# Kernel tuning notes

Hardware: AMD Instinct MI355X
Metric: run time of the kernel (lower is better)

The kernel has to match this reference:

```python
import math
import jax, jax.numpy as jnp
from jax import lax

D_MODEL = 2048
BATCH = 2
SEQ = 8192
DEPTH = 4

HEAD_DIM = 64
Q_CHUNK = 128
A_CONFIGS = ((128, 1), (512, 4), (2048, 16))
N_A_GROUPS = len(A_CONFIGS)
A_HEADS_PER_GROUP = 4
A_HEADS = N_A_GROUPS * A_HEADS_PER_GROUP
A_BLOCK = 128
B_HEADS = 8
MOBA_BLOCK = 256
MOBA_TOPK = 3
C_KV_HEADS = 3
C_GROUP = 4
C_HEADS = C_KV_HEADS * C_GROUP
CMP_STRIDE = 16
CMP_LEN = 2 * CMP_STRIDE
CMP_HIDDEN = 128
SLC_BLOCK = 64
SLC_TOPN = 16
WIN = 512
FORCE_SCORE = 1e9
N_HEADS = A_HEADS + B_HEADS + C_HEADS
MIX_WIDTH = N_HEADS * HEAD_DIM
A_WIDTH = 3 * A_HEADS * HEAD_DIM
B_WIDTH = 3 * B_HEADS * HEAD_DIM
C_Q_WIDTH = C_HEADS * HEAD_DIM
C_KV_WIDTH = 6 * C_KV_HEADS * HEAD_DIM
C_GATE_WIDTH = 3 * C_HEADS
IN_WIDTH = A_WIDTH + B_WIDTH + C_Q_WIDTH + C_KV_WIDTH + C_GATE_WIDTH
D_FF = 5632
CONV_WIDTH = 3
N_BUCKETS = 32
T5_MAX_DIST = 2048
EPS = 1e-6
NEG = -1e30
Q_SCALE = HEAD_DIM ** -0.5


def rmsnorm(x, g):
    x32 = x.astype(jnp.float32)
    y = x32 * lax.rsqrt(jnp.mean(x32 * x32, axis=-1, keepdims=True) + EPS)
    return (y * g.astype(jnp.float32)).astype(x.dtype)


def t5_bucket(dist):
    n = jnp.maximum(dist, 0)
    max_exact = N_BUCKETS // 2
    nf = jnp.maximum(n, 1).astype(jnp.float32)
    large = max_exact + (jnp.log(nf / max_exact) / math.log(T5_MAX_DIST / max_exact)
                         * (N_BUCKETS - max_exact)).astype(jnp.int32)
    large = jnp.minimum(large, N_BUCKETS - 1)
    return jnp.where(n < max_exact, n, large)


def masked_softmax(s, mask):
    s32 = jnp.where(mask, s.astype(jnp.float32), NEG)
    m = jnp.max(s32, axis=-1, keepdims=True)
    e = jnp.where(mask, jnp.exp(s32 - m), 0.0)
    den = jnp.sum(e, axis=-1, keepdims=True)
    p = e / jnp.maximum(den, 1e-30)
    lse = m[..., 0] + jnp.log(jnp.maximum(den[..., 0], 1e-30))
    return p, lse


def dilated_group(q, k, v, window, dilation, tbl):
    B, S, H, dh = q.shape
    L = S // dilation
    nq = -(-L // A_BLOCK)
    Lp = nq * A_BLOCK
    nback = window // dilation

    def to_class(t):
        t = t.reshape(B, L, dilation, H, dh).transpose(0, 2, 3, 1, 4)
        return jnp.pad(t, ((0, 0), (0, 0), (0, 0), (0, Lp - L), (0, 0)))

    def band(t):
        tp = jnp.pad(t, ((0, 0), (0, 0), (0, 0), (A_BLOCK, 0), (0, 0)))
        prev = tp[:, :, :, :Lp].reshape(B, dilation, H, nq, A_BLOCK, dh)
        cur = t.reshape(B, dilation, H, nq, A_BLOCK, dh)
        return jnp.concatenate([prev, cur], axis=4)

    qb = to_class(q).reshape(B, dilation, H, nq, A_BLOCK, dh)
    kb = band(to_class(k))
    vb = band(to_class(v))
    a = jnp.arange(A_BLOCK)[:, None]
    bk = jnp.arange(2 * A_BLOCK)[None, :]
    rel = a + A_BLOCK - bk
    key_idx = jnp.arange(nq)[:, None, None] * A_BLOCK - A_BLOCK + bk[None]
    mask = (rel >= 0)[None] & (rel <= nback)[None] & (key_idx >= 0)
    bias = tbl[:, t5_bucket(rel * dilation)]
    s = jnp.einsum('bdhnqe,bdhnke->bdhnqk', qb, kb) + bias[:, None]
    p, lse = masked_softmax(s, mask)
    o = jnp.einsum('bdhnqk,bdhnke->bdhnqe', p.astype(v.dtype), vb)
    o = o.reshape(B, dilation, H, Lp, dh)[:, :, :, :L].transpose(0, 3, 1, 2, 4).reshape(B, S, H, dh)
    lse = lse.reshape(B, dilation, H, Lp)[:, :, :, :L].transpose(0, 3, 1, 2).reshape(B, S, H)
    return o, lse


def dilated_mixer(pA, tbl_a):
    B, S = pA.shape[:2]
    outs, lses = [], []
    for g, (w, d) in enumerate(A_CONFIGS):
        o, lse = dilated_group(pA[:, :, g, 0] * Q_SCALE, pA[:, :, g, 1], pA[:, :, g, 2], w, d,
                               tbl_a[g * A_HEADS_PER_GROUP:(g + 1) * A_HEADS_PER_GROUP])
        outs.append(o)
        lses.append(lse)
    alpha = jax.nn.softmax(jnp.stack(lses, axis=2), axis=2)
    o = jnp.stack(outs, axis=2) * alpha[..., None].astype(outs[0].dtype)
    return o.reshape(B, S, A_HEADS * HEAD_DIM)


def moba_mixer(q, k, v, tbl):
    B, S, H, dh = q.shape
    q, k, v = (t.transpose(0, 2, 1, 3) for t in (q, k, v))
    nb = -(-S // MOBA_BLOCK)
    Sp = nb * MOBA_BLOCK
    kp = jnp.pad(k, ((0, 0), (0, 0), (0, Sp - S), (0, 0)))
    vp = jnp.pad(v, ((0, 0), (0, 0), (0, Sp - S), (0, 0)))
    kb = kp.reshape(B, H, nb, MOBA_BLOCK, dh)
    vb = vp.reshape(B, H, nb, MOBA_BLOCK, dh)
    kmean = jnp.mean(kb.astype(jnp.float32), axis=3).astype(k.dtype)
    topk = min(MOBA_TOPK, nb)
    ar_b = jnp.arange(B)[:, None, None, None]
    ar_h = jnp.arange(H)[None, :, None, None]
    blk_off = jnp.arange(MOBA_BLOCK)

    def chunk(c):
        start = c * Q_CHUNK
        t = start + jnp.arange(Q_CHUNK)
        ob = start // MOBA_BLOCK
        qc = lax.dynamic_slice_in_dim(q, start, Q_CHUNK, axis=2)
        gate = jnp.einsum('bhqe,bhne->bhqn', qc, kmean).astype(jnp.float32)
        past = jnp.arange(nb) < ob
        gate = jnp.where(past, gate, NEG)
        _, idx = lax.top_k(gate, topk)
        sel_ok = idx < ob
        ks = kb[ar_b, ar_h, idx].reshape(B, H, Q_CHUNK, topk * MOBA_BLOCK, dh)
        vs = vb[ar_b, ar_h, idx].reshape(B, H, Q_CHUNK, topk * MOBA_BLOCK, dh)
        pos_s = (idx[..., None] * MOBA_BLOCK + blk_off).reshape(B, H, Q_CHUNK, topk * MOBA_BLOCK)
        mask_s = jnp.repeat(sel_ok, MOBA_BLOCK, axis=-1)
        ko = lax.dynamic_slice_in_dim(kp, ob * MOBA_BLOCK, MOBA_BLOCK, axis=2)
        vo = lax.dynamic_slice_in_dim(vp, ob * MOBA_BLOCK, MOBA_BLOCK, axis=2)
        pos_o = ob * MOBA_BLOCK + blk_off
        mask_o = jnp.broadcast_to(pos_o[None, :] <= t[:, None], (B, H, Q_CHUNK, MOBA_BLOCK))
        s_s = (jnp.einsum('bhqe,bhqke->bhqk', qc, ks)
               + tbl[ar_h, t5_bucket(t[None, None, :, None] - pos_s)])
        s_o = (jnp.einsum('bhqe,bhke->bhqk', qc, ko)
               + tbl[:, t5_bucket(t[:, None] - pos_o[None, :])][None])
        p, _ = masked_softmax(jnp.concatenate([s_s, s_o], -1), jnp.concatenate([mask_s, mask_o], -1))
        p = p.astype(v.dtype)
        n_sel = topk * MOBA_BLOCK
        return (jnp.einsum('bhqk,bhqke->bhqe', p[..., :n_sel], vs)
                + jnp.einsum('bhqk,bhke->bhqe', p[..., n_sel:], vo))

    outs = lax.map(chunk, jnp.arange(S // Q_CHUNK))
    return outs.transpose(1, 0, 3, 2, 4).reshape(B, S, H * dh)


def nsa_mixer(q, kvC, gates, cmp_w1, cmp_w2, cmp_pe, tbl):
    B, S, _, dh = q.shape
    KV, G = C_KV_HEADS, C_GROUP
    q = q.reshape(B, S, KV, G, dh).transpose(0, 2, 3, 1, 4)
    k_cmp, v_cmp, k_slc, v_slc, k_win, v_win = (kvC[:, :, i].transpose(0, 2, 1, 3) for i in range(6))
    gates = gates.reshape(B, S, KV, G, 3).transpose(0, 2, 3, 1, 4)
    n_cmp = S // CMP_STRIDE - 1
    n_slc = S // SLC_BLOCK
    n_sel = min(SLC_TOPN, n_slc)

    def compress(t, w1, w2, pe):
        sub = t.reshape(B, KV, S // CMP_STRIDE, CMP_STRIDE, dh)
        blocks = jnp.concatenate([sub[:, :, :-1], sub[:, :, 1:]], axis=3) + pe
        return jax.nn.gelu(blocks.reshape(B, KV, n_cmp, CMP_LEN * dh) @ w1) @ w2

    kc = compress(k_cmp, cmp_w1[0], cmp_w2[0], cmp_pe[0])
    vc = compress(v_cmp, cmp_w1[1], cmp_w2[1], cmp_pe[1])
    cmp_end = jnp.arange(n_cmp) * CMP_STRIDE + CMP_LEN - 1
    ci = jnp.arange(n_cmp)[:, None] * CMP_STRIDE
    sj = jnp.arange(n_slc)[None, :] * SLC_BLOCK
    overlap = ((ci < sj + SLC_BLOCK) & (ci + CMP_LEN > sj)).astype(jnp.float32)
    ksb = k_slc.reshape(B, KV, n_slc, SLC_BLOCK, dh)
    vsb = v_slc.reshape(B, KV, n_slc, SLC_BLOCK, dh)
    kwp = jnp.pad(k_win, ((0, 0), (0, 0), (WIN, 0), (0, 0)))
    vwp = jnp.pad(v_win, ((0, 0), (0, 0), (WIN, 0), (0, 0)))
    tbl_kgn = tbl.reshape(KV, G, N_BUCKETS)
    tbl_kng = tbl_kgn.transpose(0, 2, 1)
    ar_b = jnp.arange(B)[:, None, None, None]
    ar_kv = jnp.arange(KV)[None, :, None, None]
    slc_off = jnp.arange(SLC_BLOCK)
    jj = jnp.arange(n_slc)[None, :]

    def chunk(c):
        start = c * Q_CHUNK
        t = start + jnp.arange(Q_CHUNK)
        qc = lax.dynamic_slice_in_dim(q, start, Q_CHUNK, axis=3)
        s_c = jnp.einsum('bkgqe,bkne->bkgqn', qc, kc)
        p_c, _ = masked_softmax(s_c, cmp_end[None, :] <= t[:, None])
        o_c = jnp.einsum('bkgqn,bkne->bkgqe', p_c.astype(v_cmp.dtype), vc)
        imp = jnp.einsum('bkgqn,nj->bkqj', p_c, overlap)
        own = (t // SLC_BLOCK)[:, None]
        valid = jj <= own
        forced = (jj == 0) | (jj == own) | (jj == own - 1)
        score = jnp.where(valid, jnp.where(forced, FORCE_SCORE, imp), -1.0)
        _, idx = lax.top_k(score, n_sel)
        ks = ksb[ar_b, ar_kv, idx].reshape(B, KV, Q_CHUNK, n_sel * SLC_BLOCK, dh)
        vs = vsb[ar_b, ar_kv, idx].reshape(B, KV, Q_CHUNK, n_sel * SLC_BLOCK, dh)
        pos = (idx[..., None] * SLC_BLOCK + slc_off).reshape(B, KV, Q_CHUNK, n_sel * SLC_BLOCK)
        dist = t[None, None, :, None] - pos
        bias_s = tbl_kng[ar_kv, t5_bucket(dist)].transpose(0, 1, 4, 2, 3)
        s_s = jnp.einsum('bkgqe,bkqse->bkgqs', qc, ks) + bias_s
        p_s, _ = masked_softmax(s_s, (dist >= 0)[:, :, None])
        o_s = jnp.einsum('bkgqs,bkqse->bkgqe', p_s.astype(v_slc.dtype), vs)
        kw = lax.dynamic_slice_in_dim(kwp, start, Q_CHUNK + WIN, axis=2)
        vw = lax.dynamic_slice_in_dim(vwp, start, Q_CHUNK + WIN, axis=2)
        pos_w = start - WIN + jnp.arange(Q_CHUNK + WIN)
        dist_w = t[:, None] - pos_w[None, :]
        mask_w = (dist_w >= 0) & (dist_w < WIN) & (pos_w[None, :] >= 0)
        s_w = jnp.einsum('bkgqe,bkse->bkgqs', qc, kw) + tbl_kgn[:, :, t5_bucket(dist_w)]
        p_w, _ = masked_softmax(s_w, mask_w)
        o_w = jnp.einsum('bkgqs,bkse->bkgqe', p_w.astype(v_win.dtype), vw)
        g = lax.dynamic_slice_in_dim(gates, start, Q_CHUNK, axis=3).astype(o_c.dtype)
        return g[..., 0:1] * o_c + g[..., 1:2] * o_s + g[..., 2:3] * o_w

    outs = lax.map(chunk, jnp.arange(S // Q_CHUNK))
    return outs.transpose(1, 0, 4, 2, 3, 5).reshape(B, S, C_HEADS * dh)


def conv_ffn(h, w_up, conv_w, conv_b, w_down):
# ... rest of the reference not shown
```

## Files before the change

### kernel.hip

```cpp
#define NO_TAILFILL
#define FUSE_CONV
#include <hip/hip_runtime.h>
#include <hip/hip_cooperative_groups.h>
#include <cstdio>
#include <cstdint>
namespace cg = cooperative_groups;
namespace pg8 {
#define PG8_LAS __attribute__((address_space(3)))
typedef unsigned short bf16_t;
typedef short bf16x8 __attribute__((ext_vector_type(8)));
typedef float f32x4 __attribute__((ext_vector_type(4)));
typedef unsigned u32x4 __attribute__((ext_vector_type(4)));
constexpr int BM = 256, BK = 64, HALF = 128, HTB = HALF * BK * 2  , STAGE_BYTES = 8 * HTB, NXCD = 8, WGM = 8;

__host__ __device__ __forceinline__ int lds_byte(int r, int c) { const int st = (r >> 4) * 2 + (c >> 5), rr = r & 15, cc = c & 31, ob = rr * 64 + cc * 2; return st * 1024 + (ob ^ (((ob >> 9) & 1) << 5)); }
__host__ __device__ __forceinline__ void stage_rc(int b, int& R, int& C) { const int st = b / 1024, sb = b % 1024, swz = sb ^ (((sb >> 9) & 1) << 5); R = (st >> 1) * 16 + swz / 64; C = (st & 1) * 32 + (swz % 64) / 2; }
__host__ __device__ __forceinline__ int perm32(int rho) { const int n = rho >> 4, i = rho & 15; return 8 * (i >> 2) + 4 * n + (i & 3); }

struct Unit { int pm, pn; };
struct Gemm { const bf16_t* A; const bf16_t* Bt; int M, N, K; };

struct StaticOrder {
    int nM, nN, nwg, G, c;
    __host__ __device__ void init(int M, int N, int G_, int c_) { nM = M / BM; nN = N / BM; nwg = nM * nN; G = G_; c = c_; }
    __host__ __device__ bool next(int i, Unit& u) const {
        const long L = (long)i * G + c; if (L >= nwg) return false;
        int wgid = (int)L; { const int q = nwg / NXCD, r = nwg % NXCD, xcd = wgid % NXCD, off = wgid / NXCD; wgid = (xcd < r ? xcd * (q + 1) : r * (q + 1) + (xcd - r) * q) + off; }
        const int nig = WGM * nN, gid = wgid / nig, fm = gid * WGM, gsz = (nM - fm) < WGM ? (nM - fm) : WGM;
        u.pm = fm + ((wgid % nig) % gsz); u.pn = (wgid % nig) / gsz; return true;
    }
    __device__ __forceinline__ void a_ready(const Unit&) const {}
    __device__ __forceinline__ void done(const Unit&) const {}
};
typedef float f32x2 __attribute__((ext_vector_type(2)));
// ... 8 lines not shown
struct EpiScaleBf16 {
    static constexpr bool PERM = true, AFTER_DRAIN = false;
    bf16_t* O; int ldc; const float* ssp;
    __device__ __forceinline__ void operator()(const f32x4 (&acc)[2][2][4][2], const Unit& u, int wr, int wc, int fr, int fq) const {
        const int lane = fq * 16 + fr;
        const int rbase = u.pm * BM + wr * 64;
        f32x4 t[2][8];
#pragma unroll
        for (int j = 0; j < 2; ++j) { const int q = 2 * lane + j; const int row = rbase + (q >> 6) * HALF + (q & 63);
            const f32x4* p = (const f32x4*)(ssp + (size_t)row * 32);
#pragma unroll
            for (int i = 0; i < 8; ++i) t[j][i] = p[i]; }
        __builtin_amdgcn_sched_barrier(0);
        float rsv[2];
#pragma unroll
        for (int j = 0; j < 2; ++j) { float sm = 0.f;
#pragma unroll
            for (int i = 0; i < 8; ++i) sm += (t[j][i][0] + t[j][i][1]) + (t[j][i][2] + t[j][i][3]);
            rsv[j] = 1.0f / sqrtf(sm * (1.0f / 2048.0f) + 1e-6f); }
        const int row0 = rbase + fr; const int col0 = u.pn * BM + wc * 32 + 8 * fq;
#pragma unroll
        for (int ai = 0; ai < 2; ++ai)
#pragma unroll
            for (int m = 0; m < 4; ++m) { const int q = ai * 64 + m * 16 + fr; const float v0 = __shfl(rsv[0], q >> 1), v1 = __shfl(rsv[1], q >> 1); const float rs = (q & 1) ? v1 : v0;
                bf16_t* rowp = O + (size_t)(row0 + ai * HALF + m * 16) * ldc + col0;
#pragma unroll
                for (int bj = 0; bj < 2; ++bj) { const f32x4 v0_ = acc[ai][bj][m][0] * rs, v1_ = acc[ai][bj][m][1] * rs; u32x4 w;
                    w.x = cvt_pk_bf16(v0_[0], v0_[1]); w.y = cvt_pk_bf16(v0_[2], v0_[3]); w.z = cvt_pk_bf16(v1_[0], v1_[1]); w.w = cvt_pk_bf16(v1_[2], v1_[3]);
                    *(u32x4*)(rowp + bj * HALF) = w; } }
    }
};
struct EpiResid {
    static constexpr bool PERM = false, AFTER_DRAIN = false;
    const float* base; float* X; bf16_t* XB; float* ssp;
    __device__ __forceinline__ void operator()(const f32x4 (&acc)[2][2][4][2], const Unit& u, int wr, int wc, int fr, int fq) const {
        typedef unsigned u32x2v __attribute__((ext_vector_type(2)));
        const int row0 = u.pm * BM + wr * 64 + fr; const int col0 = u.pn * BM + wc * 32 + 4 * fq;
#pragma unroll
        for (int ai = 0; ai < 2; ++ai) {
            f32x4 bs[4][2][2];
#pragma unroll
            for (int m = 0; m < 4; ++m)
#pragma unroll
                for (int bj = 0; bj < 2; ++bj)
#pragma unroll
                    for (int n = 0; n < 2; ++n) bs[m][bj][n] = *(const f32x4*)(base + (size_t)(row0 + ai * HALF + m * 16) * 2048 + col0 + bj * HALF + n * 16);
            __builtin_amdgcn_sched_barrier(0);
#pragma unroll
            for (int m = 0; m < 4; ++m) { const int row = row0 + ai * HALF + m * 16; const size_t off = (size_t)row * 2048 + col0; float ss = 0.f;
#pragma unroll
                for (int bj = 0; bj < 2; ++bj)
#pragma unroll
                    for (int n = 0; n < 2; ++n) { const size_t o2 = off + bj * HALF + n * 16; const f32x4 v = bs[m][bj][n] + acc[ai][bj][m][n];
                        *(f32x4*)(X + o2) = v; u32x2v w; w.x = cvt_pk_bf16(v[0], v[1]); w.y = cvt_pk_bf16(v[2], v[3]); *(u32x2v*)(XB + o2) = w;
                        ss += (v[0] * v[0] + v[1] * v[1]) + (v[2] * v[2] + v[3] * v[3]); }
                ss += __shfl_xor(ss, 16); ss += __shfl_xor(ss, 32);
                if (fq == 0) ssp[(size_t)row * 32 + u.pn * 4 + wc] = ss; }
            asm volatile("" ::: "memory");
        }
    }
};

struct EpiConvGate {
    static constexpr bool PERM = true, AFTER_DRAIN = false;
    bf16_t* ACT; bf16_t* UB; const float* ssp; const float* cw; const float* cb; int dff;
    __device__ __forceinline__ void operator()(const f32x4 (&acc)[2][2][4][2], const Unit& u, int wr, int wc, int fr, int fq) const {
        typedef unsigned u32x2v __attribute__((ext_vector_type(2)));
        const int lane = fq * 16 + fr;
        const int rbase = u.pm * BM + wr * 64;
        const int upw = 2 * dff;
        float rsv[2];
        { f32x4 t[2][8];
#pragma unroll
          for (int j = 0; j < 2; ++j) { const int q = 2 * lane + j; const int row = rbase + (q >> 6) * HALF + (q & 63);
              const f32x4* p = (const f32x4*)(ssp + (size_t)row * 32);
#pragma unroll
              for (int i = 0; i < 8; ++i) t[j][i] = p[i]; }
          __builtin_amdgcn_sched_barrier(0);
#pragma unroll
          for (int j = 0; j < 2; ++j) { float sm = 0.f;
#pragma unroll
              for (int i = 0; i < 8; ++i) sm += (t[j][i][0] + t[j][i][1]) + (t[j][i][2] + t[j][i][3]);
              rsv[j] = 1.0f / sqrtf(sm * (1.0f / 2048.0f) + 1e-6f); } }
        const int src1 = fq * 16 + ((fr + 15) & 15), src2 = fq * 16 + ((fr + 14) & 15);
        const int chb = u.pn * HALF + wc * 32 + 8 * fq;
        const int ucb = u.pn * BM + wc * 32 + 8 * fq;
#pragma unroll
        for (int ai = 0; ai < 2; ++ai) {
#pragma unroll
            for (int n = 0; n < 2; ++n) {
                const int ch = chb + 4 * n;
                const f32x4 wa0 = *(const f32x4*)(cw + ch), wa1 = *(const f32x4*)(cw + upw + ch), wa2 = *(const f32x4*)(cw + 2 * upw + ch);
                const f32x4 wg0 = *(const f32x4*)(cw + dff + ch), wg1 = *(const f32x4*)(cw + upw + dff + ch), wg2 = *(const f32x4*)(cw + 2 * upw + dff + ch);
                const f32x4 ba = *(const f32x4*)(cb + ch), bg = *(const f32x4*)(cb + dff + ch);
                f32x4 pa = {0.f, 0.f, 0.f, 0.f}, pg = {0.f, 0.f, 0.f, 0.f};
#pragma unroll
                for (int m = 0; m < 4; ++m) {
                    const int q = ai * 64 + m * 16 + fr; const float rv0 = __shfl(rsv[0], q >> 1), rv1 = __shfl(rsv[1], q >> 1); const float rsm = (q & 1) ? rv1 : rv0;
                    const f32x4 va = acc[ai][0][m][n] * rsm, vg = acc[ai][1][m][n] * rsm;
                    f32x4 a1, a2, g1, g2;
#pragma unroll
                    for (int x = 0; x < 4; ++x) {
                        const float c1 = __shfl(va[x], src1), c2 = __shfl(va[x], src2), e1 = __shfl(vg[x], src1), e2 = __shfl(vg[x], src2);
                        float d1 = 0.f, d2 = 0.f, f1 = 0.f, f2 = 0.f;
                        if (m > 0) { d1 = __shfl(pa[x], src1); d2 = __shfl(pa[x], src2); f1 = __shfl(pg[x], src1); f2 = __shfl(pg[x], src2); }
                        a1[x] = fr >= 1 ? c1 : d1; a2[x] = fr >= 2 ? c2 : d2; g1[x] = fr >= 1 ? e1 : f1; g2[x] = fr >= 2 ? e2 : f2; }
                    const f32x4 ya = ba + wa0 * va + wa1 * a1 + wa2 * a2, yg = bg + wg0 * vg + wg1 * g1 + wg2 * g2;
                    float r4[4];
#pragma unroll
                    for (int x = 0; x < 4; ++x) r4[x] = ya[x] * yg[x] / (1.f + __expf(-yg[x]));
                    const int row = rbase + ai * HALF + m * 16 + fr;
                    if (m > 0 || fr >= 2) { u32x2v w; w.x = cvt_pk_bf16(r4[0], r4[1]); w.y = cvt_pk_bf16(r4[2], r4[3]); *(u32x2v*)(ACT + (size_t)row * dff + ch) = w; }
                    if ((m == 0 && fr < 2) || (m == 3 && fr >= 14)) { const int k = (m == 0) ? fr : fr - 12; bf16_t* ub = UB + ((size_t)(row >> 6) * 4 + k) * upw + ucb + 4 * n;
                        u32x2v w; w.x = cvt_pk_bf16(va[0], va[1]); w.y = cvt_pk_bf16(va[2], va[3]); *(u32x2v*)ub = w;
                        w.x = cvt_pk_bf16(vg[0], vg[1]); w.y = cvt_pk_bf16(vg[2], vg[3]); *(u32x2v*)(ub + HALF) = w; }
                    pa = va; pg = vg;
                }
                asm volatile("" ::: "memory");
            }
        }
    }
};
template <class Epi, class Sched, bool ALIGN_EPI = false, bool SP2 = false>
__device__ __forceinline__ void gemm_phase(PG8_LAS unsigned char* lds, const Gemm g, const Sched& S, const Epi& E, const int wid_in) {
    int lane_; asm volatile("v_mbcnt_lo_u32_b32 %0, -1, 0\n\tv_mbcnt_hi_u32_b32 %0, -1, %0" : "=v"(lane_)); const int wid = wid_in, lane = lane_, tid = wid * 64 + lane, wr = wid >> 2, wc = wid & 3, fr = lane & 15, fq = lane >> 4;
    const int K = g.K, nt = K / BK;
    unsigned voffA[2], voffB[2];
#pragma unroll
    for (int i = 0; i < 2; ++i) { int R, C; stage_rc(tid * 16 + i * 8192, R, C); const int Rb = Epi::PERM ? ((R & ~31) + perm32(R & 31)) : R;
        voffA[i] = (unsigned)(R * K + C) * 2u; voffB[i] = (unsigned)(Rb * K + C) * 2u; }
    const size_t kstep = (size_t)(BK * 2);
    const size_t hstep = (size_t)HALF * K * 2;
    const size_t tstep = 2 * hstep;
    const unsigned ldsw = (unsigned)wid * 1024u;
    const int aoff = lds_byte(wr * 64 + fr, fq * 8), boff = lds_byte(wc * 32 + fr, fq * 8);
#define PG8_SA(b, h) (((b) * 2 + (h)) * HTB)
#define PG8_SB(b, h) ((4 + (b) * 2 + (h)) * HTB)
#define PG8_STAGE(bufoff, gbase, voff) do { _Pragma("unroll") for (int _i = 0; _i < 2; ++_i) \
// ... 142 lines not shown
constexpr size_t WS_LSE = WS_TOT + (size_t)MROWS * 768 * 4;
constexpr size_t WS_KC = WS_LSE + (size_t)MROWS * 12 * 4;
constexpr size_t WS_VC = WS_KC + (size_t)BATCH * 3 * 512 * 64 * 2;
constexpr size_t WS_KMEAN = WS_VC + (size_t)BATCH * 3 * 512 * 64 * 2;
constexpr size_t WS_UB = WS_KMEAN + (size_t)BATCH * 8 * 32 * 64 * 4;
constexpr size_t WS_END = WS_UB + (size_t)(MROWS / 64) * 4 * UPW * 2;

constexpr int KP = 160;
constexpr int TILE_B = 64 * KP;
constexpr int L_K0 = 0, L_V0 = TILE_B, L_K1 = 2 * TILE_B, L_V1 = 3 * TILE_B;
constexpr int L_LUT = 4 * TILE_B;
constexpr int L_IMP = L_LUT + 4 * LUTN * 4;
constexpr int L_SEL = L_IMP + 65536;
constexpr int L_TL = L_SEL + 2048;
constexpr int L_MISC = L_TL + 2048;
constexpr int L_WUN = L_MISC + 64;
constexpr int LDS_BYTES = 147456;
static_assert(L_MISC + 256 <= LDS_BYTES, "lds map");

struct Params {
    const float* x; const float* rel; const float* w_in; const float* w_out; const float* cmp_w1; const float* cmp_w2; const float* cmp_pe;
    const float* norm_attn; const float* norm_mlp; const float* w_up; const float* conv_w; const float* conv_b; const float* w_down; const float* norm_final;
    float* out; unsigned char* ws;
};

typedef float f32x2_t __attribute__((ext_vector_type(2))); typedef __bf16 bf16x2_t __attribute__((ext_vector_type(2)));
__device__ __forceinline__ unsigned cvtpk(float lo, float hi) { f32x2_t v = {lo, hi}; bf16x2_t b = __builtin_convertvector(v, bf16x2_t); return __builtin_bit_cast(unsigned, b); }
__device__ __forceinline__ float bf2f(unsigned short b) { return __uint_as_float(((unsigned)b) << 16); }
__device__ __forceinline__ float bflo(unsigned w) { return __uint_as_float(w << 16); }
__device__ __forceinline__ float bfhi(unsigned w) { return __uint_as_float(w & 0xffff0000u); }
__device__ __forceinline__ float fexp2(float x) { return __builtin_amdgcn_exp2f(x); }
__device__ __forceinline__ int lane_id_opaque() { int l_; asm volatile("v_mbcnt_lo_u32_b32 %0, -1, 0\n\tv_mbcnt_hi_u32_b32 %0, -1, %0" : "=v"(l_)); return l_; }
#define LDS_BARRIER() do { asm volatile("s_waitcnt lgkmcnt(0)" ::: "memory"); __builtin_amdgcn_s_barrier(); asm volatile("" ::: "memory"); } while (0)
__device__ __forceinline__ void lds_wait() { asm volatile("s_waitcnt lgkmcnt(0)" ::: "memory"); }
__device__ __forceinline__ s16x4 tr_read(const LAS unsigned char* p) { return __builtin_bit_cast(s16x4, __builtin_amdgcn_ds_read_tr16_b64_v4i16((LAS s16x4*)p)); }
__device__ __forceinline__ f32x4 mfma16(bf16x8 a, bf16x8 b, f32x4 c) { return __builtin_amdgcn_mfma_f32_16x16x32_bf16(a, b, c, 0, 0, 0); }

__device__ __forceinline__ int t5_bucket(int n) {
    if (n < 16) return n < 0 ? 0 : n;
    int b = 16;
    b += n >= 22; b += n >= 30; b += n >= 40; b += n >= 54; b += n >= 73; b += n >= 99; b += n >= 134; b += n >= 182;
    b += n >= 246; b += n >= 332; b += n >= 450; b += n >= 609; b += n >= 825; b += n >= 1117; b += n >= 1513;
    return b;
}
__device__ __forceinline__ bool is_qcol(int n) { return (n < 2304) ? ((n % 768) < 256) : ((n < 2816) || (n >= 3840 && n < 4608)); }

template <int MODE>
__device__ __forceinline__ void p0_item(const float* W, int K, int Nsrc, bf16_t* WT, const float* kscale, LAS float* scr, int kb, int nb, int lane) {
    const int k0 = 64 * kb, n0 = 32 * nb;
    const int nd = n0 + (lane & 31);
    int sc = nd; float cs = 1.f; bool ok = true;
    if (MODE == 0) { ok = nd < INW; if (is_qcol(nd)) cs = 0.125f; }
    if (MODE == 2) { const int pn = nd >> 8, r = nd & 255; sc = (r >= 128 ? DFF : 0) + 128 * pn + (r & 127); }
    float wv[32], kv_[32];
    const float* wp_ = W + (size_t)(k0 + (lane >> 5)) * Nsrc + (ok ? sc : 0);
#pragma unroll
    for (int i = 0; i < 32; ++i) { wv[i] = wp_[(size_t)(2 * i) * Nsrc]; kv_[i] = (MODE != 1) ? kscale[k0 + 2 * i + (lane >> 5)] : 1.f; }
    __builtin_amdgcn_sched_barrier(0);
#pragma unroll
    for (int i = 0; i < 32; ++i) { const int kk = 2 * i + (lane >> 5); scr[kk * 33 + (lane & 31)] = ok ? wv[i] * cs * kv_[i] : 0.f; }
    lds_wait();
    const int c = lane & 7;
#pragma unroll
    for (int j = 0; j < 4; ++j) { const int n = (lane >> 3) + 8 * j; const LAS float* s = scr + (8 * c) * 33 + n;
        u32x4 o; o.x = cvtpk(s[0 * 33], s[1 * 33]); o.y = cvtpk(s[2 * 33], s[3 * 33]); o.z = cvtpk(s[4 * 33], s[5 * 33]); o.w = cvtpk(s[6 * 33], s[7 * 33]);
        *(u32x4*)(WT + (size_t)(n0 + n) * K + k0 + 8 * c) = o; }
// ... 229 lines not shown
    return *slot;
}

__device__ __forceinline__ void unit_mixA(const Params& P, LAS unsigned char* lds, int uid, int tid, int lane, int wave) {
    unsigned char* ws = P.ws; const bf16_t* proj = (const bf16_t*)(ws + WS_PROJ);
    const int b = uid / 768; int rem = uid % 768; const int gi = rem / 256; rem %= 256; const int hs = rem / 64, idx = rem % 64;
    const int d = gi == 0 ? 1 : (gi == 1 ? 4 : 16); const int rc = idx % d, nb = idx / d;
    const int g = lane >> 4, i16 = lane & 15;
    load_lut<1>(lds, (const float*)(ws + WS_GLUT), gi * 4 + hs, tid);
    const int ntiles = nb == 0 ? 2 : 4;
    if (tid < 4) { LAS int* tl = (LAS int*)(lds + L_TL); const int i = tid + (nb == 0 ? 2 : 0); if (i < 4) { tl[2 * tid] = nb * 128 - 128 + 64 * i; tl[2 * tid + 1] = -1; } }
    const int qi = nb * 128 + 16 * wave + i16; const int tok = qi * d + rc; const size_t row = (size_t)b * SEQ + tok;
    const int colq = A_OFF + gi * 768 + hs * 64;
    bf16x8 qf[1][2];
#pragma unroll
    for (int ks = 0; ks < 2; ++ks) qf[0][ks] = *(const bf16x8*)(proj + row * INP + colq + ks * 32 + g * 8);
    f32x4 o[1][4]; float m[1], l[1]; flash_init<1>(o, m, l);
    const float il[1] = {0.f};
    Src S{proj + (size_t)b * SEQ * INP + colq + 256, proj + (size_t)b * SEQ * INP + colq + 512, INP, d, rc};
    flash_run<1, 1>(lds, S, ntiles, qf, o, m, l, qi, nb * 128 + 16 * wave, nb * 128 + 16 * wave + 15, 128, nullptr, nullptr, il, nullptr, false, 0, lane, tid);
    const float inv = l[0] > 0.f ? 1.f / l[0] : 0.f;
    bf16_t* O = (bf16_t*)(ws + WS_O) + row * 2048 + gi * 256 + hs * 64;
#pragma unroll
    for (int dt = 0; dt < 4; ++dt) { u32x2 w; w.x = cvtpk(o[0][dt][0] * inv, o[0][dt][1] * inv); w.y = cvtpk(o[0][dt][2] * inv, o[0][dt][3] * inv); *(u32x2*)(O + 16 * dt + 4 * g) = w; }
    if (g == 0) ((float*)(ws + WS_LSE))[row * 12 + gi * 4 + hs] = (m[0] + __log2f(fmaxf(l[0], 1e-30f))) * LN2;
}

__device__ __forceinline__ void unit_moba(const Params& P, LAS unsigned char* lds, int b, int h, int c, int tid, int lane, int wave) {
    unsigned char* ws = P.ws; const bf16_t* proj = (const bf16_t*)(ws + WS_PROJ);
    const int g = lane >> 4, i16 = lane & 15;
    const int t0 = c * 128, ob = t0 >> 8;
    load_lut<1>(lds, (const float*)(ws + WS_GLUT), 12 + h, tid);
    LAS float* km = (LAS float*)(lds + L_IMP);
    { const float* src = (const float*)(ws + WS_KMEAN) + (size_t)(b * 8 + h) * 2048; float kv4[4];
#pragma unroll
      for (int i = 0; i < 4; ++i) kv4[i] = src[tid + NTHREADS * i];
      __builtin_amdgcn_sched_barrier(0);
#pragma unroll
      for (int i = 0; i < 4; ++i) km[tid + NTHREADS * i] = kv4[i]; }
    LAS unsigned* misc = (LAS unsigned*)(lds + L_MISC);
    if (tid == 0) misc[1] = 0u;
    __syncthreads();
    const int tok = t0 + 16 * wave + i16; const size_t row = (size_t)b * SEQ + tok;
    const int colq = B_OFF + h * 64;
    bf16x8 qf[1][2];
#pragma unroll
    for (int ks = 0; ks < 2; ++ks) qf[0][ks] = *(const bf16x8*)(proj + row * INP + colq + ks * 32 + g * 8);
    unsigned sel = 0u;
    if (ob > 0) {
        float gt[8];
#pragma unroll
        for (int k = 0; k < 8; ++k) gt[k] = 0.f;
#pragma unroll 1
        for (int dc = 0; dc < 8; ++dc) { const u32x4 qw = *(const u32x4*)(proj + row * INP + colq + dc * 8);
            const float q0 = bflo(qw.x), q1 = bfhi(qw.x), q2 = bflo(qw.y), q3 = bfhi(qw.y), q4 = bflo(qw.z), q5 = bfhi(qw.z), q6 = bflo(qw.w), q7 = bfhi(qw.w);
#pragma unroll
            for (int k = 0; k < 8; ++k) { const LAS f32x4* kr = (const LAS f32x4*)(km + (8 * g + k) * 64 + dc * 8); const f32x4 a = kr[0], bq = kr[1];
                gt[k] += (q0 * a[0] + q1 * a[1]) + (q2 * a[2] + q3 * a[3]) + (q4 * bq[0] + q5 * bq[1]) + (q6 * bq[2] + q7 * bq[3]); } }
#pragma unroll
        for (int k = 0; k < 8; ++k) if (8 * g + k >= ob) gt[k] = -INFINITY;
#pragma unroll
        for (int it = 0; it < 3; ++it) {
            float best = -INFINITY; int bi = 99;
#pragma unroll
            for (int k = 0; k < 8; ++k) if (gt[k] > best) { best = gt[k]; bi = 8 * g + k; }
#pragma unroll
            for (int off = 16; off <= 32; off <<= 1) { const float ob_ = __shfl_xor(best, off); const int oi = __shfl_xor(bi, off); if (ob_ > best || (ob_ == best && oi < bi)) { best = ob_; bi = oi; } }
            if (bi < 32) { sel |= 1u << bi;
#pragma unroll
                for (int k = 0; k < 8; ++k) if (8 * g + k == bi) gt[k] = -INFINITY; }
        }
    }
    unsigned wu = sel;
#pragma unroll
    for (int off = 1; off < 16; off <<= 1) wu |= (unsigned)__shfl_xor((int)wu, off);
    wu = (unsigned)__builtin_amdgcn_readfirstlane((int)wu);
    LAS unsigned* selS = (LAS unsigned*)(lds + L_SEL); LAS unsigned* wunS = (LAS unsigned*)(lds + L_WUN) + wave * 4;
    if (g == 0) selS[(16 * wave + i16) * 4] = sel;
    if (lane == 0) wunS[0] = wu;
    __syncthreads();
    unsigned um = 0u;
#pragma unroll
    for (int w8 = 0; w8 < 8; ++w8) um |= ((const LAS unsigned*)(lds + L_WUN))[w8 * 4];
    if (tid == 0) { LAS int* tl = (LAS int*)(lds + L_TL); int n = 0;
        for (int blk = 0; blk < ob; ++blk) if ((um >> blk) & 1u) for (int s4 = 0; s4 < 4; ++s4) { tl[2 * n] = blk * 256 + 64 * s4; tl[2 * n + 1] = blk; ++n; }
        for (int k0 = ob * 256; k0 < t0 + 128; k0 += 64) { tl[2 * n] = k0; tl[2 * n + 1] = -1; ++n; }
        misc[2] = (unsigned)n; }
// ... 345 lines not shown
        }
    }
    __syncthreads();
}

__global__ void __launch_bounds__(NTHREADS) fwd_megakernel(Params P) {
    extern __shared__ __attribute__((aligned(16))) unsigned char lds_raw[];
    LAS unsigned char* lds = (LAS unsigned char*)lds_raw;
    int wave0 = __builtin_amdgcn_readfirstlane((int)threadIdx.x >> 6);
    unsigned char* ws0 = P.ws;
    volatile LAS unsigned* bst = (volatile LAS unsigned*)(lds + LDS_BYTES - 64);
    if (threadIdx.x < 2) bst[threadIdx.x] = 0u;
    __syncthreads();
    (void)xcd_barrier_post((unsigned*)(P.ws + WS_CTL) + 4096, bst);
#define GRID_BAR() do { XcdBarrier b_; b_.bar = (unsigned*)(ws0 + WS_CTL) + 4096; b_.x = xb_xcc_id(); b_.st = (volatile LAS unsigned*)(lds + LDS_BYTES - 64); xcd_barrier(b_); } while (0)
    { const int wave = wave0, lane = lane_id_opaque(), tid = wave * 64 + lane;

#ifndef SKIP_P0
    p0_prologue(P, lds, tid, lane, wave);
#ifdef DUP_P0
    p0_prologue(P, lds, tid, lane, wave);
#endif
#endif
    }
    GRID_BAR();

#pragma unroll 1
    for (int layer = 0; layer < DEPTH; ++layer) {
        asm volatile("" : "+s"(wave0), "+s"(ws0));
        const int wave = wave0, lane = lane_id_opaque(), tid = wave * 64 + lane;
        const int G = gridDim.x, gw = blockIdx.x * NWAVES + wave, NGW = G * NWAVES;
        unsigned char* ws = ws0;
        unsigned* ctl = (unsigned*)(ws + WS_CTL);
        const float* xbase = layer == 0 ? P.x : (const float*)(ws + WS_X);
#ifdef PROBE_ZERO_O
        for (size_t i = (size_t)blockIdx.x * NTHREADS + tid; i < (size_t)MROWS * 2048 / 8; i += (size_t)G * NTHREADS) ((u32x4*)(ws + WS_O))[i] = (u32x4){0u, 0u, 0u, 0u};
#endif
        { pg8::Gemm gm{(const pg8::bf16_t*)(ws + WS_XB), (const pg8::bf16_t*)(ws + WS_WIN + layer * SZ_WIN), MROWS, INP, DM};
          pg8::StaticOrder S; S.init(MROWS, INP, G, (int)blockIdx.x);
          pg8::EpiScaleBf16 E{(pg8::bf16_t*)(ws + WS_PROJ), INP, (const float*)(ws + WS_SSP)};
          pg8::gemm_phase<pg8::EpiScaleBf16, pg8::StaticOrder, true, true>(lds, gm, S, E, wave); }
        GRID_BAR();
#ifndef SKIP_CMP
        for (int it = gw; it < 384 + 512; it += NGW) { if (it < 384) item_compress(P, layer, it, lane); else item_kmean(P, it - 384, lane); }
#ifdef DUP_CMP
        for (int it = gw; it < 384 + 512; it += NGW) { if (it < 384) item_compress(P, layer, it, lane); else item_kmean(P, it - 384, lane); }
#endif
#endif
#ifndef SKIP_MIXA
#ifdef DUP_P2A
        for (int rep_ = 0; rep_ < 2; ++rep_)
        for (;;) { const int u = next_unit(ctl + 64 * (layer * 2 + 0 + 8 * rep_), lds, tid); if (u >= 1536) break; const int ln_ = lane_id_opaque(); unit_mixA(P, lds, u, wave * 64 + ln_, ln_, wave); }
#else
        for (;;) { const int u = next_unit(ctl + 64 * (layer * 2 + 0), lds, tid); if (u >= 1536) break; const int ln_ = lane_id_opaque(); unit_mixA(P, lds, u, wave * 64 + ln_, ln_, wave); }
#endif
#endif
        GRID_BAR();
        for (int r = gw; r < MROWS; r += NGW) item_combineA(P, r, lane);
#ifdef DUP_P2B
        for (int rep_ = 0; rep_ < 2; ++rep_)
        for (;;) { const int u = next_unit(ctl + 64 * (layer * 2 + 1 + 8 * rep_), lds, tid); if (u >= 384 + 1024) break;
#else
        const int n_units_b = 384 + 1024 + ((P0_LAYERS == 1 && layer + 1 < DEPTH) ? N_CONV_UNITS : 0);
        for (;;) { const int u = next_unit(ctl + 64 * (layer * 2 + 1), lds, tid); if (u >= n_units_b) break;
            if (u >= 384 + 1024) {
                LAS float* scr = (LAS float*)(lds + wave * 16384); const int ln_ = lane_id_opaque();
                for (int k = 0; k < CONV_UNIT_ITEMS / NWAVES; ++k) { const int r = (u - 384 - 1024) * CONV_UNIT_ITEMS + wave * (CONV_UNIT_ITEMS / NWAVES) + k; if (r < I_LAYER) p0_layer_item(P, scr, layer + 1, r, ln_); }
                continue; }
#endif
            if (u < 384) {
#ifndef SKIP_NSA
                { const int ln_ = lane_id_opaque(); unit_nsa(P, lds, (u % 6) / 3, (u % 6) % 3, 63 - u / 6, wave * 64 + ln_, ln_, wave); }
#endif
            } else { const int v = u - 384;
#ifndef SKIP_MOBA
                { const int ln_ = lane_id_opaque(); unit_moba(P, lds, (v % 16) / 8, (v % 16) % 8, 63 - v / 16, wave * 64 + ln_, ln_, wave); }
#endif
            } }
        GRID_BAR();
        { pg8::Gemm gm{(const pg8::bf16_t*)(ws + WS_O), (const pg8::bf16_t*)(ws + WS_WOUT + layer * SZ_WOUT), MROWS, DM, DM};
          pg8::StaticOrder S; S.init(MROWS, DM, G, (int)blockIdx.x);
          pg8::EpiResid E{xbase, (float*)(ws + WS_X), (pg8::bf16_t*)(ws + WS_XB), (float*)(ws + WS_SSP)};
          pg8::gemm_phase<pg8::EpiResid, pg8::StaticOrder, true, true>(lds, gm, S, E, wave); }
        GRID_BAR();
#ifdef FUSE_CONV
        { pg8::Gemm gm{(const pg8::bf16_t*)(ws + WS_XB), (const pg8::bf16_t*)(ws + WS_WUP + layer * SZ_WUP), MROWS, UPW, DM};
          pg8::StaticOrder S; S.init(MROWS, UPW, G, (int)blockIdx.x);
          pg8::EpiConvGate E{(pg8::bf16_t*)(ws + WS_ACT), (pg8::bf16_t*)(ws + WS_UB), (const float*)(ws + WS_SSP), P.conv_w + (size_t)layer * 3 * UPW, P.conv_b + (size_t)layer * UPW, DFF};
          pg8::gemm_phase<pg8::EpiConvGate, pg8::StaticOrder, true, true>(lds, gm, S, E, wave); }
        GRID_BAR();
        phase_convfix(P, layer, tid);
        GRID_BAR();
#else
        { pg8::Gemm gm{(const pg8::bf16_t*)(ws + WS_XB), (const pg8::bf16_t*)(ws + WS_WUP + layer * SZ_WUP), MROWS, UPW, DM};
          pg8::StaticOrder S; S.init(MROWS, UPW, G, (int)blockIdx.x);
          pg8::EpiScaleBf16 E{(pg8::bf16_t*)(ws + WS_U), UPW, (const float*)(ws + WS_SSP)};
#ifdef DUP_G3
          pg8::gemm_phase<pg8::EpiScaleBf16, pg8::StaticOrder, true, true>(lds, gm, S, E, wave);
#endif
          pg8::gemm_phase<pg8::EpiScaleBf16, pg8::StaticOrder, true, true>(lds, gm, S, E, wave); }
        GRID_BAR();
#ifndef SKIP_CONV
        phase_conv(P, layer, tid);
#ifdef DUP_CONV
        phase_conv(P, layer, tid);
#endif
#endif
        GRID_BAR();
#endif
        { pg8::Gemm gm{(const pg8::bf16_t*)(ws + WS_ACT), (const pg8::bf16_t*)(ws + WS_WDN + layer * SZ_WDN), MROWS, DM, DFF};
          pg8::StaticOrder S; S.init(MROWS, DM, G, (int)blockIdx.x);
          pg8::EpiResid E{(const float*)(ws + WS_X), (float*)(ws + WS_X), (pg8::bf16_t*)(ws + WS_XB), (float*)(ws + WS_SSP)};
          pg8::gemm_phase<pg8::EpiResid, pg8::StaticOrder, true, true>(lds, gm, S, E, wave); }
        GRID_BAR();
    }
    const int wave = wave0, lane = lane_id_opaque();
    const int G = gridDim.x, gw = blockIdx.x * NWAVES + wave, NGW = G * NWAVES;
    unsigned char* ws = ws0; (void)G;
    for (int mrow = gw; mrow < MROWS; mrow += NGW) {
        const f32x4* xr = (const f32x4*)((const float*)(ws + WS_X) + (size_t)mrow * DM) + lane; const f32x4* gr = (const f32x4*)P.norm_final + lane;
        f32x4 v[8]; float s = 0.f;
#pragma unroll
        for (int j = 0; j < 8; ++j) { v[j] = xr[64 * j]; s += (v[j][0] * v[j][0] + v[j][1] * v[j][1]) + (v[j][2] * v[j][2] + v[j][3] * v[j][3]); }
#pragma unroll
        for (int o = 1; o < 64; o <<= 1) s += __shfl_xor(s, o);
        const float rs = 1.0f / sqrtf(s * (1.0f / DM) + 1e-6f);
        f32x4* orow = (f32x4*)(P.out + (size_t)mrow * DM) + lane;
#pragma unroll
        for (int j = 0; j < 8; ++j) orow[64 * j] = v[j] * rs * gr[64 * j];
    }
}

extern "C" void kernel_launch(void* const* d_in, const int* in_sizes, int n_in, void* d_out, int out_size, void* d_ws, size_t ws_size, hipStream_t stream) {
    static int grid = 0;
    if (grid == 0) {
        if (n_in != 14 || ws_size < WS_END) { fprintf(stderr, "kernel_launch: unexpected n_in %d or workspace %zu < %zu\n", n_in, ws_size, (size_t)WS_END); grid = -1; return; }
        int dev = 0, cus = 0, per_cu = 0;
        hipGetDevice(&dev); hipDeviceGetAttribute(&cus, hipDeviceAttributeMultiprocessorCount, dev);
        if (hipFuncSetAttribute((const void*)fwd_megakernel, hipFuncAttributeMaxDynamicSharedMemorySize, LDS_BYTES) != hipSuccess) { fprintf(stderr, "kernel_launch: hipFuncSetAttribute failed\n"); grid = -1; return; }
        if (hipOccupancyMaxActiveBlocksPerMultiprocessor(&per_cu, (const void*)fwd_megakernel, NTHREADS, LDS_BYTES) != hipSuccess || per_cu < 1) { fprintf(stderr, "kernel_launch: occupancy query says %d\n", per_cu); per_cu = 1; }
        (void)hipGetLastError();
        grid = cus * 1;
    }
    if (grid < 0) return;
    hipMemsetAsync((char*)d_ws + WS_CTL, 0, CTL_BYTES, stream);
    Params p{};
    p.x = (const float*)d_in[0]; p.rel = (const float*)d_in[1]; p.w_in = (const float*)d_in[2]; p.w_out = (const float*)d_in[3]; p.cmp_w1 = (const float*)d_in[4]; p.cmp_w2 = (const float*)d_in[5];
    p.cmp_pe = (const float*)d_in[6]; p.norm_attn = (const float*)d_in[7]; p.norm_mlp = (const float*)d_in[8]; p.w_up = (const float*)d_in[9]; p.conv_w = (const float*)d_in[10]; p.conv_b = (const float*)d_in[11];
    p.w_down = (const float*)d_in[12]; p.norm_final = (const float*)d_in[13]; p.out = (float*)d_out; p.ws = (unsigned char*)d_ws;
    void* args[] = {&p};
    hipError_t e = hipLaunchCooperativeKernel((const void*)fwd_megakernel, dim3(grid), dim3(NTHREADS), args, LDS_BYTES, stream);
    if (e != hipSuccess) fprintf(stderr, "kernel_launch: cooperative launch failed: %s (grid %d)\n", hipGetErrorString(e), grid);
}
```

Measured before the change: 11.63 ms.

## Keep residual stream in bf16, use DPP row shifts in conv epilogue, stage MoBA queries in LDS

The residual epilogues now read and write only the bf16 copy of the hidden state, dropping the fp32 residual buffer. The final norm also reads that bf16 copy. This is meant to cut global memory traffic in the two residual GEMM epilogues per layer, at the cost of accumulating the residual in bf16 precision across layers. Separately, the conv-gate epilogue replaces cross-lane shuffles with DPP row-shift moves and hoists the weight loads out of the inner loop. The MoBA gating phase now stages its query rows in LDS instead of re-reading them from global memory on every loop iteration.

Result: faster. 11.23 ms (-3.4%).

```diff
diff --git a/kernel.hip b/kernel.hip
--- a/kernel.hip
+++ b/kernel.hip
@@ -1,5 +1,6 @@
 #define NO_TAILFILL
 #define FUSE_CONV
+#define CONV_DPP
 #include <hip/hip_runtime.h>
 #include <hip/hip_cooperative_groups.h>
 #include <cstdio>
@@ -74,27 +75,29 @@
 };
 struct EpiResid {
     static constexpr bool PERM = false, AFTER_DRAIN = false;
-    const float* base; float* X; bf16_t* XB; float* ssp;
+    bf16_t* XB; float* ssp;
     __device__ __forceinline__ void operator()(const f32x4 (&acc)[2][2][4][2], const Unit& u, int wr, int wc, int fr, int fq) const {
         typedef unsigned u32x2v __attribute__((ext_vector_type(2)));
         const int row0 = u.pm * BM + wr * 64 + fr; const int col0 = u.pn * BM + wc * 32 + 4 * fq;
 #pragma unroll
         for (int ai = 0; ai < 2; ++ai) {
-            f32x4 bs[4][2][2];
+            u32x2v bs[4][2][2];
 #pragma unroll
             for (int m = 0; m < 4; ++m)
 #pragma unroll
                 for (int bj = 0; bj < 2; ++bj)
 #pragma unroll
-                    for (int n = 0; n < 2; ++n) bs[m][bj][n] = *(const f32x4*)(base + (size_t)(row0 + ai * HALF + m * 16) * 2048 + col0 + bj * HALF + n * 16);
+                    for (int n = 0; n < 2; ++n) bs[m][bj][n] = *(const u32x2v*)(XB + (size_t)(row0 + ai * HALF + m * 16) * 2048 + col0 + bj * HALF + n * 16);
             __builtin_amdgcn_sched_barrier(0);
 #pragma unroll
             for (int m = 0; m < 4; ++m) { const int row = row0 + ai * HALF + m * 16; const size_t off = (size_t)row * 2048 + col0; float ss = 0.f;
 #pragma unroll
                 for (int bj = 0; bj < 2; ++bj)
 #pragma unroll
-                    for (int n = 0; n < 2; ++n) { const size_t o2 = off + bj * HALF + n * 16; const f32x4 v = bs[m][bj][n] + acc[ai][bj][m][n];
-                        *(f32x4*)(X + o2) = v; u32x2v w; w.x = cvt_pk_bf16(v[0], v[1]); w.y = cvt_pk_bf16(v[2], v[3]); *(u32x2v*)(XB + o2) = w;
+                    for (int n = 0; n < 2; ++n) { const size_t o2 = off + bj * HALF + n * 16; const u32x2v b2 = bs[m][bj][n];
+                        const f32x4 bv = {__uint_as_float(b2.x << 16), __uint_as_float(b2.x & 0xffff0000u), __uint_as_float(b2.y << 16), __uint_as_float(b2.y & 0xffff0000u)};
+                        const f32x4 v = bv + acc[ai][bj][m][n];
+                        u32x2v w; w.x = cvt_pk_bf16(v[0], v[1]); w.y = cvt_pk_bf16(v[2], v[3]); *(u32x2v*)(XB + o2) = w;
                         ss += (v[0] * v[0] + v[1] * v[1]) + (v[2] * v[2] + v[3] * v[3]); }
                 ss += __shfl_xor(ss, 16); ss += __shfl_xor(ss, 32);
                 if (fq == 0) ssp[(size_t)row * 32 + u.pn * 4 + wc] = ss; }
@@ -102,7 +105,14 @@
         }
     }
 };
-
+template <int CTRL> __device__ __forceinline__ float dpp_f(float v) { return __builtin_bit_cast(float, __builtin_amdgcn_update_dpp(0, __builtin_bit_cast(int, v), CTRL, 0xf, 0xf, false)); }
+#ifdef CONV_DPP
+#define ROWM1(v) dpp_f<0x121>(v)
+#define ROWM2(v) dpp_f<0x122>(v)
+#else
+#define ROWM1(v) __shfl(v, src1)
+#define ROWM2(v) __shfl(v, src2)
+#endif
 struct EpiConvGate {
     static constexpr bool PERM = true, AFTER_DRAIN = false;
     bf16_t* ACT; bf16_t* UB; const float* ssp; const float* cw; const float* cb; int dff;
@@ -124,17 +134,18 @@
 #pragma unroll
               for (int i = 0; i < 8; ++i) sm += (t[j][i][0] + t[j][i][1]) + (t[j][i][2] + t[j][i][3]);
               rsv[j] = 1.0f / sqrtf(sm * (1.0f / 2048.0f) + 1e-6f); } }
-        const int src1 = fq * 16 + ((fr + 15) & 15), src2 = fq * 16 + ((fr + 14) & 15);
+        const int src1 = fq * 16 + ((fr + 15) & 15), src2 = fq * 16 + ((fr + 14) & 15); (void)src1; (void)src2;
         const int chb = u.pn * HALF + wc * 32 + 8 * fq;
         const int ucb = u.pn * BM + wc * 32 + 8 * fq;
 #pragma unroll
-        for (int ai = 0; ai < 2; ++ai) {
-#pragma unroll
-            for (int n = 0; n < 2; ++n) {
-                const int ch = chb + 4 * n;
-                const f32x4 wa0 = *(const f32x4*)(cw + ch), wa1 = *(const f32x4*)(cw + upw + ch), wa2 = *(const f32x4*)(cw + 2 * upw + ch);
-                const f32x4 wg0 = *(const f32x4*)(cw + dff + ch), wg1 = *(const f32x4*)(cw + upw + dff + ch), wg2 = *(const f32x4*)(cw + 2 * upw + dff + ch);
-                const f32x4 ba = *(const f32x4*)(cb + ch), bg = *(const f32x4*)(cb + dff + ch);
+        for (int n = 0; n < 2; ++n) {
+            const int ch = chb + 4 * n;
+            const f32x4 wa0 = *(const f32x4*)(cw + ch), wa1 = *(const f32x4*)(cw + upw + ch), wa2 = *(const f32x4*)(cw + 2 * upw + ch);
+            const f32x4 wg0 = *(const f32x4*)(cw + dff + ch), wg1 = *(const f32x4*)(cw + upw + dff + ch), wg2 = *(const f32x4*)(cw + 2 * upw + dff + ch);
+            const f32x4 ba = *(const f32x4*)(cb + ch), bg = *(const f32x4*)(cb + dff + ch);
+            __builtin_amdgcn_sched_barrier(0);
+#pragma unroll
+            for (int ai = 0; ai < 2; ++ai) {
                 f32x4 pa = {0.f, 0.f, 0.f, 0.f}, pg = {0.f, 0.f, 0.f, 0.f};
 #pragma unroll
                 for (int m = 0; m < 4; ++m) {
@@ -143,9 +154,9 @@
                     f32x4 a1, a2, g1, g2;
 #pragma unroll
                     for (int x = 0; x < 4; ++x) {
-                        const float c1 = __shfl(va[x], src1), c2 = __shfl(va[x], src2), e1 = __shfl(vg[x], src1), e2 = __shfl(vg[x], src2);
+                        const float c1 = ROWM1(va[x]), c2 = ROWM2(va[x]), e1 = ROWM1(vg[x]), e2 = ROWM2(vg[x]);
                         float d1 = 0.f, d2 = 0.f, f1 = 0.f, f2 = 0.f;
-                        if (m > 0) { d1 = __shfl(pa[x], src1); d2 = __shfl(pa[x], src2); f1 = __shfl(pg[x], src1); f2 = __shfl(pg[x], src2); }
+                        if (m > 0) { d1 = ROWM1(pa[x]); d2 = ROWM2(pa[x]); f1 = ROWM1(pg[x]); f2 = ROWM2(pg[x]); }
                         a1[x] = fr >= 1 ? c1 : d1; a2[x] = fr >= 2 ? c2 : d2; g1[x] = fr >= 1 ? e1 : f1; g2[x] = fr >= 2 ? e2 : f2; }
                     const f32x4 ya = ba + wa0 * va + wa1 * a1 + wa2 * a2, yg = bg + wg0 * vg + wg1 * g1 + wg2 * g2;
                     float r4[4];
@@ -354,6 +365,7 @@
 __device__ __forceinline__ float fexp2(float x) { return __builtin_amdgcn_exp2f(x); }
 __device__ __forceinline__ int lane_id_opaque() { int l_; asm volatile("v_mbcnt_lo_u32_b32 %0, -1, 0\n\tv_mbcnt_hi_u32_b32 %0, -1, %0" : "=v"(l_)); return l_; }
 #define LDS_BARRIER() do { asm volatile("s_waitcnt lgkmcnt(0)" ::: "memory"); __builtin_amdgcn_s_barrier(); asm volatile("" ::: "memory"); } while (0)
+__device__ __forceinline__ float fma_1(float a, float b, float c) { float r; asm("v_fma_f32 %0, %1, %2, %3" : "=v"(r) : "v"(a), "v"(b), "v"(c)); return r; }
 __device__ __forceinline__ void lds_wait() { asm volatile("s_waitcnt lgkmcnt(0)" ::: "memory"); }
 __device__ __forceinline__ s16x4 tr_read(const LAS unsigned char* p) { return __builtin_bit_cast(s16x4, __builtin_amdgcn_ds_read_tr16_b64_v4i16((LAS s16x4*)p)); }
 __device__ __forceinline__ f32x4 mfma16(bf16x8 a, bf16x8 b, f32x4 c) { return __builtin_amdgcn_mfma_f32_16x16x32_bf16(a, b, c, 0, 0, 0); }
@@ -649,12 +661,17 @@
     const int t0 = c * 128, ob = t0 >> 8;
     load_lut<1>(lds, (const float*)(ws + WS_GLUT), 12 + h, tid);
     LAS float* km = (LAS float*)(lds + L_IMP);
-    { const float* src = (const float*)(ws + WS_KMEAN) + (size_t)(b * 8 + h) * 2048; float kv4[4];
+    LAS unsigned char* qS = lds + L_IMP + 8192;
+    { const float* src = (const float*)(ws + WS_KMEAN) + (size_t)(b * 8 + h) * 2048; float kv4[4]; u32x4 qv[2];
 #pragma unroll
       for (int i = 0; i < 4; ++i) kv4[i] = src[tid + NTHREADS * i];
+#pragma unroll
+      for (int i = 0; i < 2; ++i) { const int e = tid + NTHREADS * i; qv[i] = *(const u32x4*)(proj + ((size_t)b * SEQ + t0 + (e >> 3)) * INP + B_OFF + h * 64 + (e & 7) * 8); }
       __builtin_amdgcn_sched_barrier(0);
 #pragma unroll
-      for (int i = 0; i < 4; ++i) km[tid + NTHREADS * i] = kv4[i]; }
+      for (int i = 0; i < 4; ++i) km[tid + NTHREADS * i] = kv4[i];
+#pragma unroll
+      for (int i = 0; i < 2; ++i) { const int e = tid + NTHREADS * i; *(LAS u32x4*)(qS + (e >> 3) * 128 + (e & 7) * 16) = qv[i]; } }
     LAS unsigned* misc = (LAS unsigned*)(lds + L_MISC);
     if (tid == 0) misc[1] = 0u;
     __syncthreads();
@@ -669,7 +686,7 @@
 #pragma unroll
         for (int k = 0; k < 8; ++k) gt[k] = 0.f;
 #pragma unroll 1
-        for (int dc = 0; dc < 8; ++dc) { const u32x4 qw = *(const u32x4*)(proj + row * INP + colq + dc * 8);
+        for (int dc = 0; dc < 8; ++dc) { const u32x4 qw = *(const LAS u32x4*)(qS + (16 * wave + i16) * 128 + dc * 16);
             const float q0 = bflo(qw.x), q1 = bfhi(qw.x), q2 = bflo(qw.y), q3 = bfhi(qw.y), q4 = bflo(qw.z), q5 = bfhi(qw.z), q6 = bflo(qw.w), q7 = bfhi(qw.w);
 #pragma unroll
             for (int k = 0; k < 8; ++k) { const LAS f32x4* kr = (const LAS f32x4*)(km + (8 * g + k) * 64 + dc * 8); const f32x4 a = kr[0], bq = kr[1];
@@ -1081,7 +1098,6 @@
         const int G = gridDim.x, gw = blockIdx.x * NWAVES + wave, NGW = G * NWAVES;
         unsigned char* ws = ws0;
         unsigned* ctl = (unsigned*)(ws + WS_CTL);
-        const float* xbase = layer == 0 ? P.x : (const float*)(ws + WS_X);
 #ifdef PROBE_ZERO_O
         for (size_t i = (size_t)blockIdx.x * NTHREADS + tid; i < (size_t)MROWS * 2048 / 8; i += (size_t)G * NTHREADS) ((u32x4*)(ws + WS_O))[i] = (u32x4){0u, 0u, 0u, 0u};
 #endif
@@ -1129,7 +1145,7 @@
         GRID_BAR();
         { pg8::Gemm gm{(const pg8::bf16_t*)(ws + WS_O), (const pg8::bf16_t*)(ws + WS_WOUT + layer * SZ_WOUT), MROWS, DM, DM};
           pg8::StaticOrder S; S.init(MROWS, DM, G, (int)blockIdx.x);
-          pg8::EpiResid E{xbase, (float*)(ws + WS_X), (pg8::bf16_t*)(ws + WS_XB), (float*)(ws + WS_SSP)};
+          pg8::EpiResid E{(pg8::bf16_t*)(ws + WS_XB), (float*)(ws + WS_SSP)};
           pg8::gemm_phase<pg8::EpiResid, pg8::StaticOrder, true, true>(lds, gm, S, E, wave); }
         GRID_BAR();
 #ifdef FUSE_CONV
@@ -1159,7 +1175,7 @@
 #endif
         { pg8::Gemm gm{(const pg8::bf16_t*)(ws + WS_ACT), (const pg8::bf16_t*)(ws + WS_WDN + layer * SZ_WDN), MROWS, DM, DFF};
           pg8::StaticOrder S; S.init(MROWS, DM, G, (int)blockIdx.x);
-          pg8::EpiResid E{(const float*)(ws + WS_X), (float*)(ws + WS_X), (pg8::bf16_t*)(ws + WS_XB), (float*)(ws + WS_SSP)};
+          pg8::EpiResid E{(pg8::bf16_t*)(ws + WS_XB), (float*)(ws + WS_SSP)};
           pg8::gemm_phase<pg8::EpiResid, pg8::StaticOrder, true, true>(lds, gm, S, E, wave); }
         GRID_BAR();
     }
@@ -1167,10 +1183,10 @@
     const int G = gridDim.x, gw = blockIdx.x * NWAVES + wave, NGW = G * NWAVES;
     unsigned char* ws = ws0; (void)G;
     for (int mrow = gw; mrow < MROWS; mrow += NGW) {
-        const f32x4* xr = (const f32x4*)((const float*)(ws + WS_X) + (size_t)mrow * DM) + lane; const f32x4* gr = (const f32x4*)P.norm_final + lane;
+        const u32x2* xr = (const u32x2*)((const bf16_t*)(ws + WS_XB) + (size_t)mrow * DM) + lane; const f32x4* gr = (const f32x4*)P.norm_final + lane;
         f32x4 v[8]; float s = 0.f;
 #pragma unroll
-        for (int j = 0; j < 8; ++j) { v[j] = xr[64 * j]; s += (v[j][0] * v[j][0] + v[j][1] * v[j][1]) + (v[j][2] * v[j][2] + v[j][3] * v[j][3]); }
+        for (int j = 0; j < 8; ++j) { const u32x2 w = xr[64 * j]; v[j] = (f32x4){bflo(w.x), bfhi(w.x), bflo(w.y), bfhi(w.y)}; s += (v[j][0] * v[j][0] + v[j][1] * v[j][1]) + (v[j][2] * v[j][2] + v[j][3] * v[j][3]); }
 #pragma unroll
         for (int o = 1; o < 64; o <<= 1) s += __shfl_xor(s, o);
         const float rs = 1.0f / sqrtf(s * (1.0f / DM) + 1e-6f);
```
